# Kernel optimization log

Hardware: AMD Instinct MI355X
Metric: run time of the kernel (lower is better)

## Reference

```python
import math
import jax, jax.numpy as jnp
from jax import lax

D_MODEL = 2048
BATCH = 16
SEQ = 2048
DEPTH = 1

GRID_W = 64
CTX_LEN = 256
D_SSM = 1024
GROUP_CH = 16
SSM_GROUPS = D_SSM // GROUP_CH
SSM_STATE = 64
N_DIR = 2
DT_MIN = 1e-3
DT_MAX = 1e-1
N_HEADS = 8
HEAD_DIM = 64
V_DIM = 2 * HEAD_DIM
D_QK = N_HEADS * 2 * HEAD_DIM
D_ATTN = N_HEADS * V_DIM
ATTN_SCALE = HEAD_DIM ** -0.5
ROPE_AXIS_DIM = HEAD_DIM // 2
ROPE_BASE = 10000.0
Q_BLOCK = 128
D_FF = ((8 * D_MODEL + 3 * 256 - 1) // (3 * 256)) * 256
D_IN = D_SSM + 2 * D_QK + D_ATTN + 2 * D_MODEL
IN_SPLITS = (D_SSM, D_SSM + D_QK, D_SSM + 2 * D_QK, D_SSM + 2 * D_QK + D_ATTN,
             D_SSM + 2 * D_QK + D_ATTN + D_MODEL)
EPS = 1e-6


def rms_norm(x, g):
    xf = x.astype(jnp.float32)
    y = xf * lax.rsqrt(jnp.mean(xf * xf, axis=-1, keepdims=True) + EPS)
    return (y * g.astype(jnp.float32)).astype(x.dtype)


def modulate(h, shift, scale):
    return h * (1.0 + scale) + shift


def axial_rope_tables(rows):
    row = jnp.repeat(jnp.arange(rows, dtype=jnp.float32), GRID_W)
    col = jnp.tile(jnp.arange(GRID_W, dtype=jnp.float32), rows)
    inv = 1.0 / (ROPE_BASE ** (jnp.arange(0, ROPE_AXIS_DIM, 2, dtype=jnp.float32) / ROPE_AXIS_DIM))
    ang_r = (row[:, None] * inv)[:, None, None, :]
    ang_c = (col[:, None] * inv)[:, None, None, :]
    return jnp.cos(ang_r), jnp.sin(ang_r), jnp.cos(ang_c), jnp.sin(ang_c)


def rope_half(x, cos, sin):
    x1, x2 = jnp.split(x, 2, axis=-1)
    return jnp.concatenate([x1 * cos - x2 * sin, x2 * cos + x1 * sin], axis=-1)


def apply_axial_rope(x, tables):
    cos_r, sin_r, cos_c, sin_c = tables
    xr, xc = jnp.split(x.astype(jnp.float32), 2, axis=-1)
    out = jnp.concatenate([rope_half(xr, cos_r, sin_r), rope_half(xc, cos_c, sin_c)], axis=-1)
    return out.astype(x.dtype)


def s5_discretise(a_re, a_im, log_dt, b_re, b_im):
    lam = lax.complex(a_re.astype(jnp.float32), a_im.astype(jnp.float32))
    dt = jnp.exp(log_dt.astype(jnp.float32))[:, None]
    lam_bar = jnp.exp(lam * dt)
    b = lax.complex(b_re.astype(jnp.float32), b_im.astype(jnp.float32))
    b_bar = ((lam_bar - 1.0) / lam)[..., None] * b
    return lam_bar, b_bar


def linear_scan(lam_bar, bu):
    a = jnp.broadcast_to(lam_bar, (1, bu.shape[1]) + lam_bar.shape)

    def combine(e1, e2):
        a1, b1 = e1
        a2, b2 = e2
        return a2 * a1, a2 * b1 + b2

    _, states = lax.associative_scan(combine, (a, bu), axis=1)
    return states


def s5_glu(y, w_glu, b_glu, dtype):
    z = jax.nn.gelu(y)
    return (z * jax.nn.sigmoid(z @ w_glu + b_glu)).astype(dtype)


def s5_branch(u_c, u_l, a_re, a_im, log_dt, b_re, b_im, c_re, c_im, d_skip, w_glu, b_glu, with_ctx):
    bsz, lc, _ = u_c.shape
    n_lat = u_l.shape[1]
    uc = u_c.astype(jnp.float32).reshape(bsz, lc, SSM_GROUPS, GROUP_CH)
    ul = u_l.astype(jnp.float32).reshape(bsz, n_lat, SSM_GROUPS, GROUP_CH)
    ys_c, ys_l = [], []
    for direction in range(N_DIR):
        rev = direction == 1
        lam_bar, b_bar = s5_discretise(a_re[direction], a_im[direction], log_dt[direction],
                                       b_re[direction], b_im[direction])
        c_mat = lax.complex(c_re[direction].astype(jnp.float32), c_im[direction].astype(jnp.float32))
        uc_d = jnp.flip(uc, axis=1) if rev else uc
        ul_d = jnp.flip(ul, axis=1) if rev else ul
        bu_c = jnp.einsum('blgc,gpc->blgp', uc_d.astype(jnp.complex64), b_bar)
        st_c = linear_scan(lam_bar, bu_c)
        bu_l = jnp.einsum('blgc,gpc->blgp', ul_d.astype(jnp.complex64), b_bar)
        bu_l = bu_l.at[:, 0].add(lam_bar * st_c[:, -1])
        st_l = linear_scan(lam_bar, bu_l)
        yl = jnp.real(jnp.einsum('blgp,gcp->blgc', st_l, c_mat))
        ys_l.append(jnp.flip(yl, axis=1) if rev else yl)
        if with_ctx:
            yc = jnp.real(jnp.einsum('blgp,gcp->blgc', st_c, c_mat))
            ys_c.append(jnp.flip(yc, axis=1) if rev else yc)
    d = d_skip.astype(jnp.float32).reshape(SSM_GROUPS, GROUP_CH)
    y_l = (ys_l[0] + ys_l[1] + d * ul).reshape(bsz, n_lat, D_SSM)
    y_l = s5_glu(y_l, w_glu, b_glu, u_l.dtype)
    y_c = None
    if with_ctx:
        y_c = (ys_c[0] + ys_c[1] + d * uc).reshape(bsz, lc, D_SSM)
        y_c = s5_glu(y_c, w_glu, b_glu, u_c.dtype)
    return y_c, y_l


def diff_attention(q, k, v, lam):
    s = jnp.einsum('bqhmd,bkhmd->bhmqk', q, k).astype(jnp.float32) * ATTN_SCALE
    p = jax.nn.softmax(s, axis=-1)
    p = p[:, :, 0] - lam * p[:, :, 1]
    return jnp.einsum('bhqk,bkhe->bqhe', p.astype(v.dtype), v)


def blocked_diff_attention(q, k, v, lam):
    bsz, n_lat, heads = q.shape[:3]
    nb = n_lat // Q_BLOCK
    qb = jnp.moveaxis(q.reshape(bsz, nb, Q_BLOCK, heads, 2, HEAD_DIM), 1, 0)
    ob = lax.map(lambda blk: diff_attention(blk, k, v, lam), qb)
    return jnp.moveaxis(ob, 0, 1).reshape(bsz, n_lat, heads, V_DIM)


def head_out(o, g, lam_init):
    return (rms_norm(o, g) * (1.0 - lam_init)).reshape(o.shape[0], o.shape[1], D_ATTN)


def branch_merge(y_ssm, o_attn, g_s, g_a, w_ps, w_pa, w_o):
    merged = jax.nn.sigmoid(g_s) * (y_ssm @ w_ps) + jax.nn.sigmoid(g_a) * (o_attn @ w_pa)
    return merged @ w_o


def swiglu(h, w_in, w_out):
    gate, up = jnp.split(h @ w_in, 2, axis=-1)
    return (jax.nn.silu(gate) * up) @ w_out


def setup_inputs(seed: int = 0) -> dict:
    key = jax.random.key(seed)
    ks = jax.random.split(key, 32)
    f32 = jnp.float32

    def nrm(k, shape, s):
        return jax.random.normal(k, shape, f32) * s

    ssm_shape = (DEPTH, N_DIR, SSM_GROUPS, SSM_STATE)
    return {
        "x": nrm(ks[0], (BATCH, SEQ, D_MODEL), 1.0),
        "c": nrm(ks[1], (BATCH, D_MODEL), 1.0),
        "ctx": nrm(ks[2], (BATCH, CTX_LEN, D_MODEL), 1.0),
        "c_ctx": nrm(ks[3], (D_MODEL,), 1.0),
        "w_ada": nrm(ks[4], (DEPTH, D_MODEL, 6 * D_MODEL), 0.5 * D_MODEL ** -0.5),
        "b_ada": nrm(ks[5], (DEPTH, 6 * D_MODEL), 0.02),
        "norm1_g": 1.0 + nrm(ks[6], (DEPTH, D_MODEL), 0.02),
        "w_in": nrm(ks[7], (DEPTH, D_MODEL, D_IN), D_MODEL ** -0.5),
        "ssm_a_re": -0.5 + nrm(ks[8], ssm_shape, 0.01),
        "ssm_a_im": jnp.pi * jnp.arange(SSM_STATE, dtype=f32) + nrm(ks[9], ssm_shape, 0.01),
        "ssm_log_dt": jax.random.uniform(ks[10], (DEPTH, N_DIR, SSM_GROUPS), f32,
                                         math.log(DT_MIN), math.log(DT_MAX)),
        "ssm_b_re": nrm(ks[11], ssm_shape + (GROUP_CH,), (2 * GROUP_CH) ** -0.5),
        "ssm_b_im": nrm(ks[12], ssm_shape + (GROUP_CH,), (2 * GROUP_CH) ** -0.5),
        "ssm_c_re": nrm(ks[13], (DEPTH, N_DIR, SSM_GROUPS, GROUP_CH, SSM_STATE), (2 * SSM_STATE) ** -0.5),
        "ssm_c_im": nrm(ks[14], (DEPTH, N_DIR, SSM_GROUPS, GROUP_CH, SSM_STATE), (2 * SSM_STATE) ** -0.5),
        "ssm_d": nrm(ks[15], (DEPTH, D_SSM), 1.0),
        "w_glu": nrm(ks[16], (DEPTH, D_SSM, D_SSM), D_SSM ** -0.5),
        "b_glu": nrm(ks[17], (DEPTH, D_SSM), 0.02),
        "lambda_q1": nrm(ks[18], (DEPTH, HEAD_DIM), 0.1),
        "lambda_k1": nrm(ks[19], (DEPTH, HEAD_DIM), 0.1),
        "lambda_q2": nrm(ks[20], (DEPTH, HEAD_DIM), 0.1),
        "lambda_k2": nrm(ks[21], (DEPTH, HEAD_DIM), 0.1),
        "subln_g": 1.0 + nrm(ks[22], (DEPTH, V_DIM), 0.02),
        "w_proj_ssm": nrm(ks[23], (DEPTH, D_SSM, D_MODEL), D_SSM ** -0.5),
        "w_proj_attn": nrm(ks[24], (DEPTH, D_ATTN, D_MODEL), D_ATTN ** -0.5),
        "w_out": nrm(ks[25], (DEPTH, D_MODEL, D_MODEL), D_MODEL ** -0.5),
        "norm2_g": 1.0 + nrm(ks[26], (DEPTH, D_MODEL), 0.02),
        "w_ffn_in": nrm(ks[27], (DEPTH, D_MODEL, 2 * D_FF), D_MODEL ** -0.5),
        "w_ffn_out": nrm(ks[28], (DEPTH, D_FF, D_MODEL), D_FF ** -0.5),
        "norm_f_g": 1.0 + nrm(ks[29], (D_MODEL,), 0.02),
    }


def reference(x, c, ctx, c_ctx, w_ada, b_ada, norm1_g, w_in, ssm_a_re, ssm_a_im, ssm_log_dt,
              ssm_b_re, ssm_b_im, ssm_c_re, ssm_c_im, ssm_d, w_glu, b_glu,
              lambda_q1, lambda_k1, lambda_q2, lambda_k2, subln_g,
              w_proj_ssm, w_proj_attn, w_out, norm2_g, w_ffn_in, w_ffn_out, norm_f_g):
    bsz, n_lat, _ = x.shape
    n_ctx = ctx.shape[1]
    rows = n_lat // GRID_W
    rope = axial_rope_tables(rows)
    silu_c = jax.nn.silu(c)
    silu_cc = jax.nn.silu(c_ctx)

    for li in range(DEPTH):
        with_ctx = li < DEPTH - 1
        lam_init = 0.8 - 0.6 * math.exp(-0.3 * li)
        mod = silu_c @ w_ada[li] + b_ada[li]
        mod_c = silu_cc @ w_ada[li] + b_ada[li]
        sh1, sc1, g1, sh2, sc2, g2 = jnp.split(mod[:, None, :], 6, axis=-1)
        sh1c, sc1c, g1c, sh2c, sc2c, g2c = jnp.split(mod_c, 6, axis=-1)

        h = modulate(rms_norm(x, norm1_g[li]), sh1, sc1)
        hc = modulate(rms_norm(ctx, norm1_g[li]), sh1c, sc1c)
        u, q, k, v, g_s, g_a = jnp.split(h @ w_in[li], IN_SPLITS, axis=-1)
        uc, qc, kc, vc, g_sc, g_ac = jnp.split(hc @ w_in[li], IN_SPLITS, axis=-1)

        y_ssm_c, y_ssm = s5_branch(uc, u, ssm_a_re[li], ssm_a_im[li], ssm_log_dt[li],
                                   ssm_b_re[li], ssm_b_im[li], ssm_c_re[li], ssm_c_im[li],
                                   ssm_d[li], w_glu[li], b_glu[li], with_ctx)

        lq1 = lambda_q1[li].astype(jnp.float32)
# ... rest of the reference not shown
```

## Files before the change

kernel.hip:

```cpp
#include <hip/hip_runtime.h>
#include <hip/hip_cooperative_groups.h>
#include <cstdio>
#include <cstdint>
namespace cg = cooperative_groups;

#define LAS __attribute__((address_space(3)))
#define DI __device__ __forceinline__
typedef unsigned short bf16_t;
typedef short bf16x8 __attribute__((ext_vector_type(8)));
typedef float f32x4 __attribute__((ext_vector_type(4)));
typedef float f32x16 __attribute__((ext_vector_type(16)));
typedef unsigned u32x4 __attribute__((ext_vector_type(4)));
typedef unsigned u32x2 __attribute__((ext_vector_type(2)));
typedef float f32x2_t __attribute__((ext_vector_type(2)));
typedef __bf16 bf16x2_t __attribute__((ext_vector_type(2)));

constexpr int DM = 2048, NB = 16, SEQ = 2048, LCTX = 256, MLAT = NB * SEQ, MCTX = NB * LCTX, MTOT = MLAT + MCTX;
constexpr int KVLEN = SEQ + LCTX;
constexpr int DFF = 5632, DIN = 8192, NMOD = 6 * DM;
constexpr int TCH = 32;
constexpr int UROWS_PAD = 1280, UK = 768;
constexpr float QSCALE = 0.125f * 1.4426950408889634f;
constexpr int NTHREADS = 512;
constexpr int LDS_BYTES = 147456;

constexpr size_t MiB = 1u << 20;
constexpr size_t WS_WIN = 0, WS_WGLU = 32 * MiB, WS_WPS = 34 * MiB, WS_WPA = 38 * MiB, WS_WOUT = 42 * MiB, WS_WFI = 50 * MiB, WS_WFO = 94 * MiB;
constexpr size_t WS_BT3 = 116 * MiB, WS_BT1 = 164 * MiB, WS_MOD = 180 * MiB, WS_ROPE = 181 * MiB, WS_LAMS = 181 * MiB + 16384, WS_LAMT = 181 * MiB + 32768, WS_CTR = 181 * MiB + 131072;
constexpr size_t WS_H = 182 * MiB, WS_OATT = 182 * MiB, WS_YSSM = 246 * MiB, WS_H2 = 182 * MiB;
constexpr size_t WS_UG = 326 * MiB, WS_S = 446 * MiB, WS_VT = 526 * MiB, WS_TMP = 326 * MiB, WS_HID = 326 * MiB;
constexpr size_t WS_Q = 598 * MiB, WS_Z = 598 * MiB, WS_K = 662 * MiB, WS_MERGED = 598 * MiB;
constexpr size_t WS_SGS = 734 * MiB, WS_SGA = 862 * MiB, WS_END = 990 * MiB;

DI unsigned pk2(float lo, float hi) { f32x2_t v = {lo, hi}; bf16x2_t b = __builtin_convertvector(v, bf16x2_t); return __builtin_bit_cast(unsigned, b); }
DI u32x2 pk4(f32x4 v) { u32x2 r; r.x = pk2(v[0], v[1]); r.y = pk2(v[2], v[3]); return r; }
DI float bf2f(unsigned h) { return __uint_as_float(h << 16); }
DI f32x4 unpk4(u32x2 w) { f32x4 r; r[0] = bf2f(w.x & 0xffffu); r[1] = bf2f(w.x >> 16); r[2] = bf2f(w.y & 0xffffu); r[3] = bf2f(w.y >> 16); return r; }
DI bf16_t f2bf1(float f) { return (bf16_t)(pk2(f, 0.f) & 0xffffu); }
DI float sigmoidf_(float x) { return __builtin_amdgcn_rcpf(1.f + __expf(-x)); }
DI float wave_sum(float v) {
#pragma unroll
    for (int o = 1; o < 64; o <<= 1) v += __shfl_xor(v, o);
    return v;
}

namespace pg8 {
constexpr int BM = 256, BK = 64, HALF = 128, HTB = HALF * BK * 2, STAGE_BYTES = 8 * HTB, NXCD = 8, WGM = 8;
__host__ __device__ __forceinline__ int lds_byte(int r, int c) { const int st = (r >> 4) * 2 + (c >> 5), rr = r & 15, cc = c & 31, ob = rr * 64 + cc * 2; return st * 1024 + (ob ^ (((ob >> 9) & 1) << 5)); }
__host__ __device__ __forceinline__ int perm32(int rho) { const int n = rho >> 4, i = rho & 15; return 8 * (i >> 2) + 4 * n + (i & 3); }
__host__ __device__ __forceinline__ void stage_rc(int b, int& R, int& C) { const int st = b / 1024, sb = b % 1024, swz = sb ^ (((sb >> 9) & 1) << 5); R = (st >> 1) * 16 + swz / 64; C = (st & 1) * 32 + (swz % 64) / 2; }

struct Unit { int pm, pn, bz; };
struct Gemm { const bf16_t* A; const bf16_t* Bt; int lda, ldb, K; size_t sA, sB; };

struct StaticOrder {
    int nM, nN, nB, nwg, G, c;
    DI void init(int nM_, int nN_, int nB_, int G_, int c_) { nM = nM_; nN = nN_; nB = nB_; nwg = nM_ * nN_; G = G_; c = c_; }
    DI bool next(int i, Unit& u) const {
        const int tot = nwg * nB; const long L = (long)i * G + c; if (L >= tot) return false;
        int wg = (int)L; { const int q = tot / NXCD, r = tot % NXCD, xcd = wg % NXCD, off = wg / NXCD; wg = (xcd < r ? xcd * (q + 1) : r * (q + 1) + (xcd - r) * q) + off; }
        u.bz = wg / nwg; const int wgid = wg % nwg;
        const int nig = WGM * nN, gid = wgid / nig, fm = gid * WGM, gsz = (nM - fm) < WGM ? (nM - fm) : WGM;
        u.pm = fm + ((wgid % nig) % gsz); u.pn = (wgid % nig) / gsz; return true;
    }
};
struct CtxOrder {
    int G, c;
    DI bool next(int i, Unit& u) const {
        const int L = i * G + c; if (L >= 16 * 12) return false;
        u.bz = 0; u.pm = 128 + L / 12; const int j = L % 12; u.pn = j < 4 ? j : j + 4; return true;
    }
};

template <class Epi, class Sched>
DI void gemm_phase(LAS unsigned char* lds, const Gemm g, const Sched& S, const Epi& E) {
    const int tid = threadIdx.x, wid = __builtin_amdgcn_readfirstlane(tid >> 6), lane = tid & 63, wr = wid >> 2, wc = wid & 3, fr = lane & 15, fq = lane >> 4;
    const int K = g.K, nt = K / BK;
    unsigned voffA[2], voffB[2];
#pragma unroll
    for (int i = 0; i < 2; ++i) { int R, C; stage_rc(tid * 16 + i * 8192, R, C); const int Rb = (R & ~31) + perm32(R & 31); voffA[i] = (unsigned)(R * g.lda + C) * 2u; voffB[i] = (unsigned)(Rb * g.ldb + C) * 2u; }
    const size_t kstep = (size_t)(BK * 2);
    const size_t hsA = (size_t)HALF * g.lda * 2, hsB = (size_t)HALF * g.ldb * 2;
    const unsigned ldsw = (unsigned)wid * 1024u;
    const int aoff = lds_byte(wr * 64 + fr, fq * 8), boff = lds_byte(wc * 32 + fr, fq * 8);
#define PG8_SA(b, h) (((b) * 2 + (h)) * HTB)
#define PG8_SB(b, h) ((4 + (b) * 2 + (h)) * HTB)
#define PG8_STAGE(bufoff, gbase, voff) do { _Pragma("unroll") for (int _i = 0; _i < 2; ++_i) \
        __builtin_amdgcn_global_load_lds((const unsigned*)((const char*)(gbase) + (voff)[_i]), (LAS unsigned*)(lds + (bufoff) + ldsw + _i * 8192), 16, 0, 0); } while (0)
#define PG8_LDA(dst, b, h) do { _Pragma("unroll") for (int m = 0; m < 4; ++m) _Pragma("unroll") for (int k = 0; k < 2; ++k) dst[m][k] = *(const LAS bf16x8*)(lds + PG8_SA(b, h) + aoff + m * 2048 + k * 1024); } while (0)
#define PG8_LDB(dst, b, h) do { _Pragma("unroll") for (int n = 0; n < 2; ++n) _Pragma("unroll") for (int k = 0; k < 2; ++k) dst[n][k] = *(const LAS bf16x8*)(lds + PG8_SB(b, h) + boff + n * 2048 + k * 1024); } while (0)
#define PG8_MMA(ai, bj, At, Bt) do { __builtin_amdgcn_s_setprio(1); _Pragma("unroll") for (int m = 0; m < 4; ++m) _Pragma("unroll") for (int n = 0; n < 2; ++n) _Pragma("unroll") for (int k = 0; k < 2; ++k) \
        acc[ai][bj][m][n] = __builtin_amdgcn_mfma_f32_16x16x32_bf16(Bt[n][k], At[m][k], acc[ai][bj][m][n], 0, 0, 0); __builtin_amdgcn_s_setprio(0); } while (0)
#define PG8_WAIT_V(n) asm volatile("s_waitcnt vmcnt(" #n ")" ::: "memory")
#define PG8_WAIT_L(n) asm volatile("s_waitcnt lgkmcnt(" #n ")" ::: "memory")
#define PG8_BAR __builtin_amdgcn_s_barrier()
#define PG8_SCHED __builtin_amdgcn_sched_barrier(0)
#define PG8_UA(u) ((const char*)g.A + ((size_t)(u).bz * g.sA + (size_t)(u).pm * BM * g.lda) * 2)
#define PG8_UB(u) ((const char*)g.Bt + ((size_t)(u).bz * g.sB + (size_t)(u).pn * BM * g.ldb) * 2)
    Unit cur, nxt; int ui = 0;
    if (!S.next(0, cur)) return;
    f32x4 acc[2][2][4][2];
#pragma unroll
    for (int a = 0; a < 2; ++a)
#pragma unroll
        for (int b = 0; b < 2; ++b)
#pragma unroll
            for (int m = 0; m < 4; ++m)
#pragma unroll
                for (int n = 0; n < 2; ++n) acc[a][b][m][n] = (f32x4){0.f, 0.f, 0.f, 0.f};
    bf16x8 At[4][2], B0[2][2], B1[2][2];
    const char* cA = PG8_UA(cur); const char* cB = PG8_UB(cur);
// ... 241 lines not shown
#pragma unroll
            for (int r = 0; r < 16; ++r) o[db][r] = 0.f;
        float mrun = -1e30f, lsum = 0.f;
        for (int t = 0; t < KVLEN / 64; ++t) {
            const bool more = (t + 1 < KVLEN / 64);
            if (more) { const bf16_t* kp = ksrc + (size_t)(t + 1) * 64 * 1024; const bf16_t* vp = vsrc + (t + 1) * 64;
                kr0 = *(const u32x4*)(kp); kr1 = *(const u32x4*)(kp + 32 * 1024); vr0 = *(const u32x4*)(vp); vr1 = *(const u32x4*)(vp + (size_t)64 * KVLEN); }
            LAS unsigned char* bufp = lds + (t & 1) * BUF;
            f32x16 st[2];
            bf16x8 kf[8];
#pragma unroll
            for (int i = 0; i < 8; ++i) kf[i] = *(const LAS bf16x8*)(bufp + kfo + (i >> 2) * 32 * KROWB + (i & 3) * 32);
            __builtin_amdgcn_sched_barrier(0);
#pragma unroll
            for (int r = 0; r < 16; ++r) { st[0][r] = 0.f; st[1][r] = 0.f; }
#pragma unroll
            for (int ds = 0; ds < 4; ++ds) { st[0] = MFMA32(kf[ds], qf[ds], st[0]); st[1] = MFMA32(kf[4 + ds], qf[ds], st[1]); }
            bf16x8 vf[16];
#pragma unroll
            for (int i = 0; i < 8; ++i) vf[i] = *(const LAS bf16x8*)(bufp + vfo + (i & 3) * 32 * VROWB + (i >> 2) * 32);
            __builtin_amdgcn_sched_barrier(0);
            float mx = st[0][0];
#pragma unroll
            for (int r = 1; r < 16; ++r) mx = fmaxf(mx, st[0][r]);
#pragma unroll
            for (int r = 0; r < 16; ++r) mx = fmaxf(mx, st[1][r]);
            mx = fmaxf(mx, __shfl_xor(mx, 32));
            if (__any(mx > mrun + 8.f)) {
                const float mn = fmaxf(mrun, mx); const float al = __builtin_amdgcn_exp2f(mrun - mn); lsum *= al; mrun = mn;
#pragma unroll
                for (int db = 0; db < 4; ++db)
#pragma unroll
                    for (int r = 0; r < 16; ++r) o[db][r] *= al;
            }
            float ps = 0.f;
#pragma unroll
            for (int kb = 0; kb < 2; ++kb)
#pragma unroll
                for (int r = 0; r < 16; ++r) { const float p = __builtin_amdgcn_exp2f(st[kb][r] - mrun); st[kb][r] = p; ps += p; }
            lsum += ps;
#pragma unroll
            for (int i = 8; i < 16; ++i) vf[i] = *(const LAS bf16x8*)(bufp + vfo + (i & 3) * 32 * VROWB + (i >> 2) * 32);
#pragma unroll
            for (int kb = 0; kb < 2; ++kb)
#pragma unroll
                for (int s = 0; s < 2; ++s) {
                    u32x4 pw; pw.x = pk2(st[kb][8 * s + 0], st[kb][8 * s + 1]); pw.y = pk2(st[kb][8 * s + 2], st[kb][8 * s + 3]); pw.z = pk2(st[kb][8 * s + 4], st[kb][8 * s + 5]); pw.w = pk2(st[kb][8 * s + 6], st[kb][8 * s + 7]);
                    const bf16x8 pb = __builtin_bit_cast(bf16x8, pw);
#pragma unroll
                    for (int db = 0; db < 4; ++db) o[db] = MFMA32(vf[(kb * 2 + s) * 4 + db], pb, o[db]);
                }
            if (more) { LAS unsigned char* nb = lds + ((t + 1) & 1) * BUF;
                *(LAS u32x4*)(nb + kdst) = kr0; *(LAS u32x4*)(nb + kdst + 32 * KROWB) = kr1; *(LAS u32x4*)(nb + vdst) = vr0; *(LAS u32x4*)(nb + vdst + 64 * VROWB) = vr1; }
            __syncthreads();
        }
        lsum += __shfl_xor(lsum, 32);
        const float inv = 1.f / lsum;
        LAS float* xp = (LAS float*)(lds + XCH_OFF) + ((w & 3) * 64) * 64 + lane;
        if (map == 1) {
#pragma unroll
            for (int db = 0; db < 4; ++db)
#pragma unroll
                for (int r = 0; r < 16; ++r) xp[(db * 16 + r) * 64] = o[db][r] * inv;
        }
        __syncthreads();
        if (map == 0) {
            float ss = 0.f;
#pragma unroll
            for (int db = 0; db < 4; ++db)
#pragma unroll
                for (int r = 0; r < 16; ++r) { const float v = o[db][r] * inv - lam * xp[(db * 16 + r) * 64]; o[db][r] = v; ss += v * v; }
            ss += __shfl_xor(ss, 32);
            const float rstd = rsqrtf(ss * (1.f / 128.f) + 1e-6f) * 0.8f;
            bf16_t* op = O + (size_t)qrow * 2048 + 1024 + h * 128;
#pragma unroll
            for (int db = 0; db < 4; ++db)
#pragma unroll
                for (int r4 = 0; r4 < 4; ++r4) { const int d0 = 32 * db + 8 * r4 + 4 * hi; const f32x4 gv = *(const f32x4*)(subln + d0); f32x4 v;
                    v[0] = o[db][4 * r4 + 0] * rstd * gv[0]; v[1] = o[db][4 * r4 + 1] * rstd * gv[1]; v[2] = o[db][4 * r4 + 2] * rstd * gv[2]; v[3] = o[db][4 * r4 + 3] * rstd * gv[3];
                    *(u32x2*)(op + d0) = pk4(v); }
        }
    }
}
}

struct Args { const float* in[30]; float* out; unsigned char* ws; int ph_lo, ph_hi, seg, pad; };

DI void transpose_item(const float* W, int K, int Nsrc, bf16_t* WT, int dest_n0, int src_n0, int k0, LAS float* scr, int lane) {
#pragma unroll 8
    for (int i = 0; i < 32; ++i) { const int kk = 2 * i + (lane >> 5); scr[kk * 33 + (lane & 31)] = W[(size_t)(k0 + kk) * Nsrc + src_n0 + (lane & 31)]; }
    asm volatile("s_waitcnt lgkmcnt(0)" ::: "memory");
    const int c = lane & 7;
#pragma unroll
    for (int j = 0; j < 4; ++j) { const int n = (lane >> 3) + 8 * j; const LAS float* s = scr + (8 * c) * 33 + n;
        u32x4 o; o.x = pk2(s[0 * 33], s[1 * 33]); o.y = pk2(s[2 * 33], s[3 * 33]); o.z = pk2(s[4 * 33], s[5 * 33]); o.w = pk2(s[6 * 33], s[7 * 33]);
        *(u32x4*)(WT + (size_t)(dest_n0 + n) * K + k0 + 8 * c) = o; }
    asm volatile("s_waitcnt lgkmcnt(0)" ::: "memory");
}

DI void mod_item(LAS unsigned char* lds, const float* cvec, const float* cctx, const float* wada, const float* bada, float* mod, int it) {
    const int tid = threadIdx.x, lane = tid & 63, w = tid >> 6;
    LAS float* sl = (LAS float*)lds + w * (17 * 256);
    for (int idx = lane; idx < 17 * 256; idx += 64) { const int r = idx >> 8, kk = idx & 255; const float cv = (r < 16) ? cvec[r * DM + 256 * w + kk] : cctx[256 * w + kk]; sl[idx] = cv * sigmoidf_(cv); }
    asm volatile("s_waitcnt lgkmcnt(0)" ::: "memory");
    const int col = it * 64 + lane;
    float acc[17];
#pragma unroll
    for (int r = 0; r < 17; ++r) acc[r] = 0.f;
    const float* wp = wada + (size_t)(256 * w) * NMOD + col;
    for (int kk = 0; kk < 256; kk += 8) {
        float wv[8];
#pragma unroll
        for (int e = 0; e < 8; ++e) wv[e] = wp[(size_t)(kk + e) * NMOD];
#pragma unroll
        for (int r = 0; r < 17; ++r) { const f32x4 s0 = *(const LAS f32x4*)(sl + r * 256 + kk), s1 = *(const LAS f32x4*)(sl + r * 256 + kk + 4);
            acc[r] += s0[0] * wv[0] + s0[1] * wv[1] + s0[2] * wv[2] + s0[3] * wv[3] + s1[0] * wv[4] + s1[1] * wv[5] + s1[2] * wv[6] + s1[3] * wv[7]; }
    }
    __syncthreads();
    LAS float* red = (LAS float*)lds;
#pragma unroll
    for (int r = 0; r < 17; ++r) red[(w * 17 + r) * 64 + lane] = acc[r];
    __syncthreads();
    for (int idx = tid; idx < 17 * 64; idx += NTHREADS) { const int r = idx >> 6, l = idx & 63; float s = bada[it * 64 + l];
#pragma unroll
        for (int ww = 0; ww < 8; ++ww) s += red[(ww * 17 + r) * 64 + l];
        mod[(size_t)r * NMOD + it * 64 + l] = s; }
    __syncthreads();
}

DI void transpose_tile64(const float* W, int K, int Nsrc, bf16_t* WT, int dest_n0, int src_n0, int k0, LAS float* scr, int lane) {
    f32x4 v[16];
    const float* src = W + (size_t)(k0 + (lane >> 4)) * Nsrc + src_n0 + (lane & 15) * 4;
#pragma unroll
    for (int i = 0; i < 16; ++i) v[i] = *(const f32x4*)(src + (size_t)(4 * i) * Nsrc);
#pragma unroll
    for (int i = 0; i < 16; ++i) { LAS float* p = scr + (4 * i + (lane >> 4)) * 65 + (lane & 15) * 4; p[0] = v[i][0]; p[1] = v[i][1]; p[2] = v[i][2]; p[3] = v[i][3]; }
    asm volatile("s_waitcnt lgkmcnt(0)" ::: "memory");
    const int c = lane & 7;
#pragma unroll
    for (int j = 0; j < 8; ++j) { const int n = (lane >> 3) + 8 * j; const LAS float* s = scr + (8 * c) * 65 + n;
        u32x4 o; o.x = pk2(s[0 * 65], s[1 * 65]); o.y = pk2(s[2 * 65], s[3 * 65]); o.z = pk2(s[4 * 65], s[5 * 65]); o.w = pk2(s[6 * 65], s[7 * 65]);
        *(u32x4*)(WT + (size_t)(dest_n0 + n) * K + k0 + 8 * c) = o; }
    asm volatile("s_waitcnt lgkmcnt(0)" ::: "memory");
}

DI void mod_item128(LAS unsigned char* lds, const float* cvec, const float* cctx, const float* wada, const float* bada, float* mod, int it) {
    const int tid = threadIdx.x, lane = tid & 63, w = tid >> 6;
    LAS float* sl = (LAS float*)lds + w * (17 * 256);
    for (int idx = lane; idx < 17 * 256; idx += 64) { const int r = idx >> 8, kk = idx & 255; const float cv = (r < 16) ? cvec[r * DM + 256 * w + kk] : cctx[256 * w + kk]; sl[idx] = cv * sigmoidf_(cv); }
    asm volatile("s_waitcnt lgkmcnt(0)" ::: "memory");
    const int col = it * 128 + 2 * lane;
    float a0[17], a1[17];
#pragma unroll
    for (int r = 0; r < 17; ++r) { a0[r] = 0.f; a1[r] = 0.f; }
    const float* wp = wada + (size_t)(256 * w) * NMOD + col;
    for (int kk = 0; kk < 256; kk += 32) {
        f32x2_t wv[32];
#pragma unroll
        for (int e = 0; e < 32; ++e) wv[e] = *(const f32x2_t*)(wp + (size_t)(kk + e) * NMOD);
#pragma unroll
        for (int r = 0; r < 17; ++r) {
#pragma unroll
            for (int q = 0; q < 8; ++q) { const f32x4 s4 = *(const LAS f32x4*)(sl + r * 256 + kk + 4 * q);
                a0[r] += s4[0] * wv[4 * q][0] + s4[1] * wv[4 * q + 1][0] + s4[2] * wv[4 * q + 2][0] + s4[3] * wv[4 * q + 3][0];
                a1[r] += s4[0] * wv[4 * q][1] + s4[1] * wv[4 * q + 1][1] + s4[2] * wv[4 * q + 2][1] + s4[3] * wv[4 * q + 3][1]; }
        }
// ... 56 lines not shown
        if (k0 < 512) {
            const int s = k0 >> 4, c0 = k0 & 15;
#pragma unroll
            for (int e = 0; e < 8; ++e) { const int cp = c0 + e; float x;
                if (s < t) x = Km[((0 * 32 + (t - s)) * 16 + c) * 16 + cp];
                else if (s > t) x = Km[((1 * 32 + (s - t)) * 16 + c) * 16 + cp];
                else x = Km[(c) * 16 + cp] + Km[((32) * 16 + c) * 16 + cp] + (c == cp ? dsk[g * 16 + c] : 0.f);
                v[e] = x; }
        } else {
            const int kk = k0 - 512, sec = kk >> 6, p0 = kk & 63, d = sec >> 1, part = sec & 1; const int jj = d == 0 ? t + 1 : TCH - t;
#pragma unroll
            for (int e = 0; e < 8; ++e) { const int p = p0 + e;
                const float cr = Cm[(d * 16 + c) * 130 + p * 2], ci = Cm[(d * 16 + c) * 130 + p * 2 + 1];
                const float lr = Lam[((d * 33 + jj) * 64 + p) * 2], li = Lam[((d * 33 + jj) * 64 + p) * 2 + 1];
                v[e] = part == 0 ? (cr * lr - ci * li) : -(cr * li + ci * lr); }
        }
        u32x4 o; o.x = pk2(v[0], v[1]); o.y = pk2(v[2], v[3]); o.z = pk2(v[4], v[5]); o.w = pk2(v[6], v[7]);
        *(u32x4*)(B3 + (size_t)n * UK + k0) = o;
    }
    bf16_t* B1 = Bt1 + (size_t)g * 256 * 512;
    for (int idx = tid; idx < 256 * 64; idx += NTHREADS) {
        const int n = idx >> 6, k0 = (idx & 63) * 8; const int s = k0 >> 4, c0 = k0 & 15; const int d = n >> 7, part = (n >> 6) & 1, p = n & 63;
        const int ee = d == 0 ? (TCH - 1 - s) : s;
        const float lr = Lam[((d * 33 + ee) * 64 + p) * 2], li = Lam[((d * 33 + ee) * 64 + p) * 2 + 1];
        float v[8];
#pragma unroll
        for (int e = 0; e < 8; ++e) { const float br = Bb[((d * 64 + p) * 16 + c0 + e) * 2], bi = Bb[((d * 64 + p) * 16 + c0 + e) * 2 + 1]; v[e] = part == 0 ? (lr * br - li * bi) : (lr * bi + li * br); }
        u32x4 o; o.x = pk2(v[0], v[1]); o.y = pk2(v[2], v[3]); o.z = pk2(v[4], v[5]); o.w = pk2(v[6], v[7]);
        *(u32x4*)(B1 + (size_t)n * 512 + k0) = o;
    }
    for (int idx = tid; idx < 128; idx += NTHREADS) { const int d = idx >> 6, p = idx & 63; lamT[((g * 2 + d) * 64 + p) * 2] = Lam[((d * 33 + 32) * 64 + p) * 2]; lamT[((g * 2 + d) * 64 + p) * 2 + 1] = Lam[((d * 33 + 32) * 64 + p) * 2 + 1]; }
    __syncthreads();
}

DI void normmod_row(const float* xr, const float* gv, const float* sh, const float* sc, bf16_t* orow, int lane) {
    f32x4 v[8]; float ss = 0.f;
#pragma unroll
    for (int j = 0; j < 8; ++j) { v[j] = *(const f32x4*)(xr + 4 * lane + 256 * j); ss += (v[j][0] * v[j][0] + v[j][1] * v[j][1]) + (v[j][2] * v[j][2] + v[j][3] * v[j][3]); }
    const float rstd = rsqrtf(wave_sum(ss) * (1.f / DM) + 1e-6f);
#pragma unroll
    for (int j = 0; j < 8; ++j) { const int c = 4 * lane + 256 * j; const f32x4 g4 = *(const f32x4*)(gv + c), s4 = *(const f32x4*)(sh + c), c4 = *(const f32x4*)(sc + c);
        const f32x4 y = (v[j] * rstd * g4) * (c4 + 1.f) + s4; *(u32x2*)(orow + c) = pk4(y); }
}

constexpr int NPH = 14;
__global__ void __launch_bounds__(NTHREADS, 2) fwd_kernel(Args args) {
    extern __shared__ __attribute__((aligned(16))) unsigned char lds_raw[];
    LAS unsigned char* lds = (LAS unsigned char*)lds_raw;
    cg::grid_group grid = cg::this_grid();
    const int tid = threadIdx.x, lane = tid & 63, wave = __builtin_amdgcn_readfirstlane(tid >> 6);
    const int G = gridDim.x, cb = blockIdx.x;
    const int gw = cb * 8 + wave, NGW = G * 8;
    unsigned char* ws = args.ws;
    const float* x = args.in[0]; float* out = args.out;
#define Wt_in ((bf16_t*)(ws + WS_WIN))
#define Wt_glu ((bf16_t*)(ws + WS_WGLU))
#define Wt_ps ((bf16_t*)(ws + WS_WPS))
#define Wt_pa ((bf16_t*)(ws + WS_WPA))
#define Wt_out ((bf16_t*)(ws + WS_WOUT))
#define Wt_fi ((bf16_t*)(ws + WS_WFI))
#define Wt_fo ((bf16_t*)(ws + WS_WFO))
#define Bt3 ((bf16_t*)(ws + WS_BT3))
#define Bt1 ((bf16_t*)(ws + WS_BT1))
#define mod ((float*)(ws + WS_MOD))
#define rope ((float*)(ws + WS_ROPE))
#define lamS ((float*)(ws + WS_LAMS))
#define lamT ((float*)(ws + WS_LAMT))
#define Hb ((bf16_t*)(ws + WS_H))
#define Oatt ((bf16_t*)(ws + WS_OATT))
#define Yssm ((bf16_t*)(ws + WS_YSSM))
#define H2 ((bf16_t*)(ws + WS_H2))
#define Ug ((bf16_t*)(ws + WS_UG))
#define Sst ((float*)(ws + WS_S))
#define Vt ((bf16_t*)(ws + WS_VT))
#define tmp ((bf16_t*)(ws + WS_TMP))
#define Hid ((bf16_t*)(ws + WS_HID))
#define Qb ((bf16_t*)(ws + WS_Q))
#define Zb ((bf16_t*)(ws + WS_Z))
#define Kb ((bf16_t*)(ws + WS_K))
#define Mg ((bf16_t*)(ws + WS_MERGED))
#define SGs ((bf16_t*)(ws + WS_SGS))
#define SGa ((bf16_t*)(ws + WS_SGA))
    const int lo = args.ph_lo, hi_ph = args.ph_hi;
#define IN(k) (lo <= (k) && (k) < hi_ph)
#define SEAM(k) do { if (IN(k) && IN((k) + 1)) grid.sync(); } while (0)

    if (IN(0)) {
        if (cb == 0) {
            for (int idx = tid; idx < 64 * 16; idx += NTHREADS) { const int pos = idx >> 4, f = idx & 15; const float inv = powf(10000.f, -(float)f / 16.f); const float a = (float)pos * inv; rope[idx * 2] = cosf(a); rope[idx * 2 + 1] = sinf(a); }
            if (tid == 0) { float s1 = 0.f, s2 = 0.f; for (int i = 0; i < 64; ++i) { s1 += args.in[18][i] * args.in[19][i]; s2 += args.in[20][i] * args.in[21][i]; } lamS[0] = expf(s1) - expf(s2) + 0.2f; }
        }
        {
            constexpr int T0 = 32 * 128, T1 = 16 * 16, T2 = 16 * 32, T3 = 16 * 32, T4 = 32 * 32, T5 = 32 * 176, T6 = 88 * 32;
            constexpr int NITEMS = 64 + 96 + (T0 + T1 + T2 + T3 + T4 + T5 + T6) / 8;
            LAS int* qslot = (LAS int*)(lds + LDS_BYTES - 16);
            int* ctr = (int*)(ws + WS_CTR) + args.seg * 16;
            LAS float* scr = (LAS float*)(lds + wave * 16640);
            for (;;) {
                __syncthreads();
                if (tid == 0) *qslot = atomicAdd(ctr, 1);
                __syncthreads();
                const int it = *qslot;
                if (it >= NITEMS) break;
                if (it < 64) { if (args.pad & 1) ssm_coef_item(lds, args.in, Bt3, Bt1, lamT, it); }
                else if (it < 160) { if (args.pad & 2) mod_item128(lds, args.in[1], args.in[3], args.in[4], args.in[5], mod, it - 64); }
                else if (args.pad & 4) {
                    int r = (it - 160) * 8 + wave;
                    if (r < T0) { const int nblk = 128, kb = r / nblk, nb = r % nblk; transpose_tile64(args.in[7], DM, DIN, Wt_in, nb * 64, nb * 64, kb * 64, scr, lane); }
                    else if ((r -= T0) < T1) { const int nblk = 16, kb = r / nblk, nb = r % nblk; transpose_tile64(args.in[16], 1024, 1024, Wt_glu, nb * 64, nb * 64, kb * 64, scr, lane); }
                    else if ((r -= T1) < T2) { const int nblk = 32, kb = r / nblk, nb = r % nblk; transpose_tile64(args.in[23], 2048, DM, Wt_ps, nb * 64, nb * 64, kb * 64, scr, lane); }
                    else if ((r -= T2) < T3) { const int nblk = 32, kb = r / nblk, nb = r % nblk; transpose_tile64(args.in[24], 2048, DM, Wt_ps + 1024, nb * 64, nb * 64, kb * 64, scr, lane); }
                    else if ((r -= T3) < T4) { const int nblk = 32, kb = r / nblk, nb = r % nblk; transpose_tile64(args.in[25], DM, DM, Wt_out, nb * 64, nb * 64, kb * 64, scr, lane); }
                    else if ((r -= T4) < T5) { const int nblk = 176, kb = r / nblk, nb = r % nblk; const int n0 = nb * 64, tile = n0 >> 8, within = n0 & 255;
                        const int src = within < 128 ? tile * 128 + within : DFF + tile * 128 + (within - 128);
                        transpose_tile64(args.in[27], DM, 2 * DFF, Wt_fi, n0, src, kb * 64, scr, lane); }
                    else { r -= T5; const int nblk = 32, kb = r / nblk, nb = r % nblk; transpose_tile64(args.in[28], DFF, DM, Wt_fo, nb * 64, nb * 64, kb * 64, scr, lane); }
                }
            }
        }
    }
    SEAM(0);
    if (IN(1)) {
        for (int row = gw; row < MTOT; row += NGW) {
            const float* xr = row < MLAT ? x + (size_t)row * DM : args.in[2] + (size_t)(row - MLAT) * DM;
            const float* mr = mod + (size_t)(row < MLAT ? (row >> 11) : 16) * NMOD;
            normmod_row(xr, args.in[6], mr, mr + DM, Hb + (size_t)row * DM, lane);
        }
    }
    SEAM(1);
    if (IN(2)) {
        pg8::Gemm g{Hb, Wt_in, DM, DM, DM, 0, 0};
        pg8::EpiInProj E{Ug, Qb, Kb, Vt, SGs, SGa, rope};
        { pg8::StaticOrder S; S.init(MLAT / 256, DIN / 256, 1, G, cb); pg8::gemm_phase(lds, g, S, E); }
        { pg8::CtxOrder S{G, cb}; pg8::gemm_phase(lds, g, S, E); }
    }
    SEAM(2);
    if (IN(3)) {
        pg8::Gemm g{Ug, Bt1, UK, 512, 512, (size_t)UROWS_PAD * UK, (size_t)256 * 512};
        pg8::EpiSsm1 E{Sst};
        pg8::StaticOrder S; S.init(UROWS_PAD / 256, 1, 64, G, cb); pg8::gemm_phase(lds, g, S, E);
    }
    SEAM(3);
    if (IN(4)) {
        for (int idx = cb * NTHREADS + tid; idx < NB * 64 * 2 * 64; idx += G * NTHREADS) {
            const int p = idx & 63, d = (idx >> 6) & 1, g = (idx >> 7) & 63, b = idx >> 13;
            const float lr = lamT[((g * 2 + d) * 64 + p) * 2], li = lamT[((g * 2 + d) * 64 + p) * 2 + 1];
            const float* Sg = Sst + (size_t)g * UROWS_PAD * 256 + d * 128 + p;
            bf16_t* Up = Ug + (size_t)g * (UROWS_PAD * UK) + 512 + d * 128 + p;
            float hr = 0.f, hi = 0.f;
#pragma unroll
            for (int kk = 0; kk < 8; ++kk) { const int k = d ? 7 - kk : kk; const float* sp = Sg + (size_t)(1024 + b * 8 + k) * 256; const float sr = sp[0], si = sp[64];
                const float nr = lr * hr - li * hi + sr, ni = lr * hi + li * hr + si; hr = nr; hi = ni; }
#pragma unroll 8
            for (int kk = 0; kk < 64; ++kk) { const int k = d ? 63 - kk : kk; const int row = b * 64 + k; bf16_t* up = Up + (size_t)row * UK; up[0] = f2bf1(hr); up[64] = f2bf1(hi);
                const float* sp = Sg + (size_t)row * 256; const float sr = sp[0], si = sp[64];
                const float nr = lr * hr - li * hi + sr, ni = lr * hi + li * hr + si; hr = nr; hi = ni; }
        }
        att::attn_phase(lds, Qb, Kb, Vt, Oatt, args.in[22], lamS, G, cb);
    }
    SEAM(4);
    if (IN(5)) {
        pg8::Gemm g{Ug, Bt3, UK, UK, UK, (size_t)UROWS_PAD * UK, (size_t)512 * UK};
        pg8::EpiSsm3 E{Zb};
        pg8::StaticOrder S; S.init(4, 2, 64, G, cb); pg8::gemm_phase(lds, g, S, E);
    }
    SEAM(5);
    if (IN(6)) {
        pg8::Gemm g{Zb, Wt_glu, 1024, 1024, 1024, 0, 0};
// ... 13 lines not shown
        pg8::StaticOrder S; S.init(MLAT / 256, 8, 1, G, cb); pg8::gemm_phase(lds, g, S, E);
    }
    SEAM(9);
    if (IN(10)) {
        int ln = threadIdx.x & 63; asm volatile("" : "+v"(ln));
        for (int row = gw; row < MLAT; row += NGW) { const float* mr = mod + (size_t)(row >> 11) * NMOD; normmod_row(out + (size_t)row * DM, args.in[26], mr + 3 * DM, mr + 4 * DM, H2 + (size_t)row * DM, ln); }
    }
    SEAM(10);
    if (IN(11)) {
        pg8::Gemm g{H2, Wt_fi, DM, DM, DM, 0, 0};
        pg8::EpiFfnIn E{Hid};
        pg8::StaticOrder S; S.init(MLAT / 256, 44, 1, G, cb); pg8::gemm_phase(lds, g, S, E);
    }
    SEAM(11);
    if (IN(12)) {
        pg8::Gemm g{Hid, Wt_fo, DFF, DFF, DFF, 0, 0};
        pg8::EpiResid E{out, mod + 5 * DM, out};
        pg8::StaticOrder S; S.init(MLAT / 256, 8, 1, G, cb); pg8::gemm_phase(lds, g, S, E);
    }
    SEAM(12);
    if (IN(13)) {
        const float* gf = args.in[29]; int ln = threadIdx.x & 63; asm volatile("" : "+v"(ln));
        for (int row = gw; row < MLAT; row += NGW) {
            float* xr = out + (size_t)row * DM; f32x4 v[8]; float ss = 0.f;
#pragma unroll
            for (int j = 0; j < 8; ++j) { v[j] = *(const f32x4*)(xr + 4 * ln + 256 * j); ss += (v[j][0] * v[j][0] + v[j][1] * v[j][1]) + (v[j][2] * v[j][2] + v[j][3] * v[j][3]); }
            const float rstd = rsqrtf(wave_sum(ss) * (1.f / DM) + 1e-6f);
#pragma unroll
            for (int j = 0; j < 8; ++j) { const int c = 4 * ln + 256 * j; const f32x4 g4 = *(const f32x4*)(gf + c); *(f32x4*)(xr + c) = v[j] * rstd * g4; }
        }
    }
#undef IN
#undef SEAM
#undef Wt_in
#undef Wt_glu
#undef Wt_ps
#undef Wt_pa
#undef Wt_out
#undef Wt_fi
#undef Wt_fo
#undef Bt3
#undef Bt1
#undef mod
#undef rope
#undef lamS
#undef lamT
#undef Hb
#undef Oatt
#undef Yssm
#undef H2
#undef Ug
#undef Sst
#undef Vt
#undef tmp
#undef Hid
#undef Qb
#undef Zb
#undef Kb
#undef Mg
#undef SGs
#undef SGa
}

#ifndef SEGMENTS
#define SEGMENTS 0, 14, 7, -1
#endif
extern "C" void kernel_launch(void* const* d_in, const int* in_sizes, int n_in, void* d_out, int out_size, void* d_ws, size_t ws_size, hipStream_t stream) {
    static int grid = 0;
    if (grid == 0) {
        if (n_in != 30 || out_size != MLAT * DM || ws_size < WS_END) { fprintf(stderr, "kernel_launch: unexpected shapes (n_in %d out %d ws %zu)\n", n_in, out_size, ws_size); grid = -1; return; }
        int dev = 0, cus = 0, per_cu = 0;
        (void)hipGetDevice(&dev);
        (void)hipDeviceGetAttribute(&cus, hipDeviceAttributeMultiprocessorCount, dev);
        if (hipFuncSetAttribute((const void*)fwd_kernel, hipFuncAttributeMaxDynamicSharedMemorySize, LDS_BYTES) != hipSuccess) { fprintf(stderr, "kernel_launch: hipFuncSetAttribute failed\n"); grid = -1; return; }
        if (hipOccupancyMaxActiveBlocksPerMultiprocessor(&per_cu, (const void*)fwd_kernel, NTHREADS, LDS_BYTES) != hipSuccess || per_cu < 1) { fprintf(stderr, "kernel_launch: occupancy query says %d\n", per_cu); per_cu = 1; }
        (void)hipGetLastError();
        grid = cus * per_cu;
        fprintf(stderr, "kernel_launch: grid %d (cus %d x %d)\n", grid, cus, per_cu);
    }
    if (grid < 0) return;
    Args a{};
    for (int i = 0; i < 30; ++i) a.in[i] = (const float*)d_in[i];
    a.out = (float*)d_out; a.ws = (unsigned char*)d_ws;
    (void)hipMemsetAsync((unsigned char*)d_ws + WS_CTR, 0, 256, stream);
    const int segs[] = {SEGMENTS};
    for (int si = 0; si + 2 < (int)(sizeof(segs) / sizeof(int)); si += 3) {
        a.ph_lo = segs[si]; a.ph_hi = segs[si + 1]; a.seg = si / 3; a.pad = segs[si + 2];
        void* kargs[] = {&a};
        hipError_t e = hipLaunchCooperativeKernel((const void*)fwd_kernel, dim3(grid), dim3(NTHREADS), kargs, LDS_BYTES, stream);
        if (e != hipSuccess) fprintf(stderr, "kernel_launch: cooperative launch failed: %s (grid %d)\n", hipGetErrorString(e), grid);
    }
}
```

Before: 4.910 ms.

## Replace cooperative grid.sync with hierarchical per-XCD atomic barrier

Replaces the cooperative-groups grid.sync at phase seams with a custom two-level barrier. Blocks first synchronize within their XCD via per-XCD counters, then one leader per XCD synchronizes on a top-level counter. The aim is to cut global-barrier latency and atomic contention on the chiplet GPU. It adds spin-wait timeouts, extra control memory to zero per launch, and the risk of subtle memory-ordering bugs.

```diff
diff --git a/kernel.hip b/kernel.hip
--- a/kernel.hip
+++ b/kernel.hip
@@ -26,7 +26,7 @@
 
 constexpr size_t MiB = 1u << 20;
 constexpr size_t WS_WIN = 0, WS_WGLU = 32 * MiB, WS_WPS = 34 * MiB, WS_WPA = 38 * MiB, WS_WOUT = 42 * MiB, WS_WFI = 50 * MiB, WS_WFO = 94 * MiB;
-constexpr size_t WS_BT3 = 116 * MiB, WS_BT1 = 164 * MiB, WS_MOD = 180 * MiB, WS_ROPE = 181 * MiB, WS_LAMS = 181 * MiB + 16384, WS_LAMT = 181 * MiB + 32768, WS_CTR = 181 * MiB + 131072;
+constexpr size_t WS_BT3 = 116 * MiB, WS_BT1 = 164 * MiB, WS_MOD = 180 * MiB, WS_ROPE = 181 * MiB, WS_LAMS = 181 * MiB + 16384, WS_LAMT = 181 * MiB + 32768, WS_CTR = 181 * MiB + 131072, WS_BAR = 181 * MiB + 131072 + 1024, CTL_ZERO_BYTES = 1024 + 4 * 3456 * 4;
 constexpr size_t WS_H = 182 * MiB, WS_OATT = 182 * MiB, WS_YSSM = 246 * MiB, WS_H2 = 182 * MiB;
 constexpr size_t WS_UG = 326 * MiB, WS_S = 446 * MiB, WS_VT = 526 * MiB, WS_TMP = 326 * MiB, WS_HID = 326 * MiB;
 constexpr size_t WS_Q = 598 * MiB, WS_Z = 598 * MiB, WS_K = 662 * MiB, WS_MERGED = 598 * MiB;
@@ -434,6 +434,74 @@
         }
     }
 }
+}
+
+#define XB_TMO      128
+#define XB_XCNT(j)  (256  + 64 * (j))
+#define XB_XSUB(j)  (1280 + 64 * (j))
+#define XB_XGEN(j)  (2304 + 64 * (j))
+#define XB_TOP      3328
+#define XB_TOPGEN   3392
+#define XCD_BAR_WORDS 3456
+#define XB_SPIN_CAP (1u << 18)
+
+__device__ __forceinline__ unsigned xb_ld(unsigned* p)              { return __hip_atomic_load(p, __ATOMIC_RELAXED, __HIP_MEMORY_SCOPE_AGENT); }
+__device__ __forceinline__ unsigned xb_add(unsigned* p, unsigned v) { return __hip_atomic_fetch_add(p, v, __ATOMIC_RELAXED, __HIP_MEMORY_SCOPE_AGENT); }
+__device__ __forceinline__ unsigned xb_xcc_id() { return (unsigned)__builtin_amdgcn_s_getreg((3 << 11) | 20) & 0xFu; }
+#define XB_SPIN(cond, bar) do { unsigned _sp = 0; while (cond) { __builtin_amdgcn_s_sleep(1); \
+    if ((++_sp & 255u) == 0u) { if (xb_ld(&(bar)[XB_TMO])) break; if (_sp > XB_SPIN_CAP) { atomicAdd(&(bar)[XB_TMO], 1u); break; } } } } while (0)
+
+struct XcdBarrier {
+    unsigned* bar; unsigned x;
+    volatile LAS unsigned* st;
+};
+
+__device__ __forceinline__ XcdBarrier xcd_barrier_post(unsigned* bar, volatile LAS unsigned* st) {
+    XcdBarrier b; b.bar = bar; b.x = xb_xcc_id(); b.st = st;
+    if (threadIdx.x == 0) (void)xb_add(&bar[XB_XCNT(b.x)], 1u);
+    return b;
+}
+__device__ __forceinline__ void xcd_barrier_complete(unsigned* bar, unsigned x, unsigned& nloc, unsigned& nx) {
+    const unsigned G = gridDim.x * gridDim.y * gridDim.z;
+    unsigned sum, cnt, mine, sp = 0u;
+    for (;;) {
+        sum = 0u; cnt = 0u; mine = 0u;
+#pragma unroll
+        for (unsigned j = 0; j < 16; ++j) { const unsigned c = xb_ld(&bar[XB_XCNT(j)]); sum += c; cnt += (c > 0u) ? 1u : 0u; mine = (j == x) ? c : mine; }
+        if (sum == G) break;
+        __builtin_amdgcn_s_sleep(1);
+        if ((++sp & 255u) == 0u) { if (xb_ld(&bar[XB_TMO])) break; if (sp > XB_SPIN_CAP) { atomicAdd(&bar[XB_TMO], 1u); break; } }
+    }
+    nloc = mine > 0u ? mine : 1u; nx = cnt > 0u ? cnt : 1u;
+}
+
+__device__ __forceinline__ void xcd_barrier(const XcdBarrier& b) {
+    asm volatile("s_waitcnt vmcnt(0)" ::: "memory");
+    __syncthreads();
+    if (threadIdx.x == 0) {
+        unsigned* bar = b.bar;
+        __builtin_amdgcn_s_waitcnt(0);
+        unsigned nloc = b.st[0], nx = b.st[1];
+        if (nloc == 0u) { xcd_barrier_complete(bar, b.x, nloc, nx); b.st[0] = nloc; b.st[1] = nx; }
+        const unsigned old = xb_add(&bar[XB_XSUB(b.x)], 1u);
+        const unsigned gen = old / nloc;
+        if (old + 1u == (gen + 1u) * nloc) {
+            __builtin_amdgcn_fence(__ATOMIC_RELEASE, "agent");
+            asm volatile("s_waitcnt vmcnt(0)" ::: "memory");
+            const unsigned og = xb_add(&bar[XB_TOP], 1u);
+            const unsigned tg = og / nx;
+            if (og + 1u == (tg + 1u) * nx) xb_add(&bar[XB_TOPGEN], 1u);
+            else XB_SPIN(xb_ld(&bar[XB_TOPGEN]) == tg, bar);
+            __builtin_amdgcn_fence(__ATOMIC_ACQUIRE, "agent");
+            xb_add(&bar[XB_XGEN(b.x)], 1u);
+            asm volatile("s_waitcnt vmcnt(0)" ::: "memory");
+        } else {
+            XB_SPIN(xb_ld(&bar[XB_XGEN(b.x)]) == gen, bar);
+            __builtin_amdgcn_fence(__ATOMIC_ACQUIRE, "agent");
+            asm volatile("s_waitcnt vmcnt(0)" ::: "memory");
+        }
+    }
+    __syncthreads();
 }
 
 struct Args { const float* in[30]; float* out; unsigned char* ws; int ph_lo, ph_hi, seg, pad; };
@@ -656,8 +724,13 @@
 #define SGs ((bf16_t*)(ws + WS_SGS))
 #define SGa ((bf16_t*)(ws + WS_SGA))
     const int lo = args.ph_lo, hi_ph = args.ph_hi;
+    volatile LAS unsigned* bst = (volatile LAS unsigned*)(lds + LDS_BYTES - 64);
+    if (tid < 2) bst[tid] = 0u;
+    __syncthreads();
+    const XcdBarrier gbar = xcd_barrier_post((unsigned*)(ws + WS_BAR) + args.seg * XCD_BAR_WORDS, bst);
+    if (args.pad == 0x7fffffff) grid.sync();
 #define IN(k) (lo <= (k) && (k) < hi_ph)
-#define SEAM(k) do { if (IN(k) && IN((k) + 1)) grid.sync(); } while (0)
+#define SEAM(k) do { if (IN(k) && IN((k) + 1)) xcd_barrier(gbar); } while (0)
 
     if (IN(0)) {
         if (cb == 0) {
@@ -837,7 +910,7 @@
     Args a{};
     for (int i = 0; i < 30; ++i) a.in[i] = (const float*)d_in[i];
     a.out = (float*)d_out; a.ws = (unsigned char*)d_ws;
-    (void)hipMemsetAsync((unsigned char*)d_ws + WS_CTR, 0, 256, stream);
+    (void)hipMemsetAsync((unsigned char*)d_ws + WS_CTR, 0, CTL_ZERO_BYTES, stream);
     const int segs[] = {SEGMENTS};
     for (int si = 0; si + 2 < (int)(sizeof(segs) / sizeof(int)); si += 3) {
         a.ph_lo = segs[si]; a.ph_hi = segs[si + 1]; a.seg = si / 3; a.pad = segs[si + 2];
```

Result: faster. 4.735 ms (-3.6%).
